# Optimization experiments

Measured on AMD Instinct MI355X. Metric: run time of the kernel, lower is better.

The kernel has to match this reference:

```python
"""One inference step of a 1-layer hybrid streaming encoder (parallel gated Conformer-conv + forgetting-attention mixers, SwiGLU FFN).

Inputs:
  x_prompt   (BATCH, SEQ, D_MODEL)          first SEQ frames of BATCH new streams (positions 0..SEQ-1)
  x_sample   (DEC_BATCH, DEC_SEQ, D_MODEL)  next DEC_SEQ frames of DEC_BATCH running streams (positions PAST_LEN..)
  cache_k    (DEPTH, DEC_BATCH, PAST_LEN, N_HEADS, HEAD_DIM)  forgetting-attention keys of past frames
  cache_v    (DEPTH, DEC_BATCH, PAST_LEN, N_HEADS, HEAD_DIM)  forgetting-attention values of past frames
  cache_logf (DEPTH, DEC_BATCH, PAST_LEN, N_HEADS)            per-row, per-head log forget value log f[j]
  state_conv (DEPTH, DEC_BATCH, CONV_WIDTH-1, D_CONV)         last 30 GLU outputs (depthwise-conv input rows)
  followed by the weights (per-layer weights carry a leading DEPTH axis).

Returns the tuple
  (y_prompt    (BATCH, SEQ, D_MODEL),
   y_sample    (DEC_BATCH, DEC_SEQ, D_MODEL),
   k_prompt    (DEPTH, BATCH, SEQ, N_HEADS, HEAD_DIM),
   v_prompt    (DEPTH, BATCH, SEQ, N_HEADS, HEAD_DIM),
   logf_prompt (DEPTH, BATCH, SEQ, N_HEADS),
   conv_prompt (DEPTH, BATCH, CONV_WIDTH-1, D_CONV),
   k_sample    (DEPTH, DEC_BATCH, DEC_SEQ, N_HEADS, HEAD_DIM),
   v_sample    (DEPTH, DEC_BATCH, DEC_SEQ, N_HEADS, HEAD_DIM),
   logf_sample (DEPTH, DEC_BATCH, DEC_SEQ, N_HEADS),
   conv_sample (DEPTH, DEC_BATCH, CONV_WIDTH-1, D_CONV))
"""
import jax, jax.numpy as jnp
from jax import lax

D_MODEL = 1024
BATCH = 4
SEQ = 4096
DEPTH = 1
DEC_BATCH = 16
DEC_SEQ = 32
PAST_LEN = 4096

N_HEADS = 8
HEAD_DIM = 64
D_ATTN = N_HEADS * HEAD_DIM
D_CONV = D_MODEL // 2
CONV_WIDTH = 31
D_FF = ((8 * D_MODEL // 3 + 255) // 256) * 256
Q_BLOCK = 128
RMS_EPS = 1e-6
LN_EPS = 1e-5
NEG = -1e30
D_IN = 2 * D_CONV + 3 * D_ATTN + N_HEADS + 2 * D_MODEL


def rmsnorm(x, g):
    xf = x.astype(jnp.float32)
    y = xf * lax.rsqrt(jnp.mean(xf * xf, axis=-1, keepdims=True) + RMS_EPS)
    return (y * g.astype(jnp.float32)).astype(x.dtype)


def layernorm(x, g, b):
    xf = x.astype(jnp.float32)
    mu = jnp.mean(xf, axis=-1, keepdims=True)
    var = jnp.mean(jnp.square(xf - mu), axis=-1, keepdims=True)
    y = (xf - mu) * lax.rsqrt(var + LN_EPS)
    return (y * g.astype(jnp.float32) + b.astype(jnp.float32)).astype(x.dtype)


def depthwise_causal(xpad, w_dw, b_dw):
    out = lax.conv_general_dilated(
        xpad, w_dw[:, None, :].astype(xpad.dtype), window_strides=(1,), padding='VALID',
        dimension_numbers=('NWC', 'WIO', 'NWC'), feature_group_count=D_CONV)
    return out + b_dw.astype(out.dtype)


def fox_block(q, k, v, cq, ck, q_pos, k_pos):
    s = jnp.einsum('bqhd,bkhd->bhqk', q.astype(jnp.float32), k.astype(jnp.float32)) * (HEAD_DIM ** -0.5)
    decay = jnp.transpose(cq, (0, 2, 1))[:, :, :, None] - jnp.transpose(ck, (0, 2, 1))[:, :, None, :]
    mask = k_pos[None, :] <= q_pos[:, None]
    s = jnp.where(mask[None, None], s + decay, NEG)
    p = jax.nn.softmax(s, axis=-1)
    return jnp.einsum('bhqk,bkhd->bqhd', p, v.astype(jnp.float32)).astype(v.dtype)


def fox_prompt(q, k, v, logf):
    B, S = q.shape[0], q.shape[1]
    c = jnp.cumsum(logf, axis=1)
    pos = jnp.arange(S)
    nb = S // Q_BLOCK
    qb = jnp.transpose(q.reshape(B, nb, Q_BLOCK, N_HEADS, HEAD_DIM), (1, 0, 2, 3, 4))
    cb = jnp.transpose(c.reshape(B, nb, Q_BLOCK, N_HEADS), (1, 0, 2, 3))
    pb = pos.reshape(nb, Q_BLOCK)
    out = lax.map(lambda a: fox_block(a[0], k, v, a[1], c, a[2], pos), (qb, cb, pb))
    return jnp.transpose(out, (1, 0, 2, 3, 4)).reshape(B, S, N_HEADS, HEAD_DIM)


def fox_sample(q, k, v, logf, cache_k, cache_v, cache_logf):
    P, T = cache_k.shape[1], q.shape[1]
    kk = jnp.concatenate([cache_k.astype(k.dtype), k], axis=1)
    vv = jnp.concatenate([cache_v.astype(v.dtype), v], axis=1)
    c = jnp.cumsum(jnp.concatenate([cache_logf.astype(jnp.float32), logf], axis=1), axis=1)
    k_pos = jnp.arange(P + T)
    q_pos = P + jnp.arange(T)
    return fox_block(q, kk, vv, c[:, P:], c, q_pos, k_pos)


def layer(x, conv_hist, attend, norm_mix_g, w_in, b_f, w_dw, b_dw, ln_g, ln_b,
          w_conv_pw, w_attn_o, w_out, norm_ffn_g, w_gate, w_up, w_down):
    B, T, _ = x.shape
    u = rmsnorm(x, norm_mix_g) @ w_in
    o = 2 * D_CONV
    glu_in = u[..., :o]
    q = u[..., o:o + D_ATTN].reshape(B, T, N_HEADS, HEAD_DIM); o += D_ATTN
    k = u[..., o:o + D_ATTN].reshape(B, T, N_HEADS, HEAD_DIM); o += D_ATTN
    v = u[..., o:o + D_ATTN].reshape(B, T, N_HEADS, HEAD_DIM); o += D_ATTN
    f_logit = u[..., o:o + N_HEADS]; o += N_HEADS
    g_conv = u[..., o:o + D_MODEL]; o += D_MODEL
    g_attn = u[..., o:o + D_MODEL]
    logf = jax.nn.log_sigmoid(f_logit.astype(jnp.float32) + b_f.astype(jnp.float32))

    a, gl = jnp.split(glu_in, 2, axis=-1)
    cu = a * jax.nn.sigmoid(gl)
    cpad = jnp.concatenate([conv_hist.astype(cu.dtype), cu], axis=1)
    new_hist = cpad[:, -(CONV_WIDTH - 1):]
    cy = jax.nn.silu(layernorm(depthwise_causal(cpad, w_dw, b_dw), ln_g, ln_b)) @ w_conv_pw

    ao = attend(q, k, v, logf).reshape(B, T, D_ATTN) @ w_attn_o

    mixed = jax.nn.sigmoid(g_conv) * cy + jax.nn.sigmoid(g_attn) * ao
    h = x + mixed @ w_out

    z = rmsnorm(h, norm_ffn_g)
    h = h + (jax.nn.silu(z @ w_gate) * (z @ w_up)) @ w_down
    return h, k, v, logf.astype(x.dtype), new_hist


def setup_inputs(seed: int = 0) -> dict:
    key = jax.random.key(seed)
    ks = jax.random.split(key, 24)
    L = DEPTH

    def nrm(k, shape, scale):
        return jax.random.normal(k, shape, jnp.float32) * scale

    return {
        "x_prompt": nrm(ks[0], (BATCH, SEQ, D_MODEL), 1.0),
        "x_sample": nrm(ks[1], (DEC_BATCH, DEC_SEQ, D_MODEL), 1.0),
        "cache_k": nrm(ks[2], (L, DEC_BATCH, PAST_LEN, N_HEADS, HEAD_DIM), 1.0),
        "cache_v": nrm(ks[3], (L, DEC_BATCH, PAST_LEN, N_HEADS, HEAD_DIM), 1.0),
        "cache_logf": jax.nn.log_sigmoid(nrm(ks[4], (L, DEC_BATCH, PAST_LEN, N_HEADS), 1.0) + 3.0),
        "state_conv": nrm(ks[5], (L, DEC_BATCH, CONV_WIDTH - 1, D_CONV), 1.0),
        "norm_mix_g": 1.0 + nrm(ks[6], (L, D_MODEL), 0.02),
        "w_in": nrm(ks[7], (L, D_MODEL, D_IN), D_MODEL ** -0.5),
        "b_f": jax.random.uniform(ks[8], (L, N_HEADS), jnp.float32, 1.0, 5.0),
        "w_dw": nrm(ks[9], (L, CONV_WIDTH, D_CONV), CONV_WIDTH ** -0.5),
        "b_dw": nrm(ks[10], (L, D_CONV), 0.02),
        "ln_g": 1.0 + nrm(ks[11], (L, D_CONV), 0.02),
        "ln_b": nrm(ks[12], (L, D_CONV), 0.02),
        "w_conv_pw": nrm(ks[13], (L, D_CONV, D_MODEL), D_CONV ** -0.5),
        "w_attn_o": nrm(ks[14], (L, D_ATTN, D_MODEL), D_ATTN ** -0.5),
        "w_out": nrm(ks[15], (L, D_MODEL, D_MODEL), D_MODEL ** -0.5),
        "norm_ffn_g": 1.0 + nrm(ks[16], (L, D_MODEL), 0.02),
        "w_gate": nrm(ks[17], (L, D_MODEL, D_FF), D_MODEL ** -0.5),
        "w_up": nrm(ks[18], (L, D_MODEL, D_FF), D_MODEL ** -0.5),
        "w_down": nrm(ks[19], (L, D_FF, D_MODEL), D_FF ** -0.5),
        "final_norm_g": 1.0 + nrm(ks[20], (D_MODEL,), 0.02),
    }


def reference(x_prompt, x_sample, cache_k, cache_v, cache_logf, state_conv,
              norm_mix_g, w_in, b_f, w_dw, b_dw, ln_g, ln_b, w_conv_pw, w_attn_o, w_out,
              norm_ffn_g, w_gate, w_up, w_down, final_norm_g):
    hp, hs = x_prompt, x_sample
    kp_l, vp_l, fp_l, cp_l = [], [], [], []
    ks_l, vs_l, fs_l, cs_l = [], [], [], []
    for l in range(DEPTH):
        wts = (norm_mix_g[l], w_in[l], b_f[l], w_dw[l], b_dw[l], ln_g[l], ln_b[l],
               w_conv_pw[l], w_attn_o[l], w_out[l], norm_ffn_g[l], w_gate[l], w_up[l], w_down[l])
        zero_hist = jnp.zeros((hp.shape[0], CONV_WIDTH - 1, D_CONV), hp.dtype)
        hp, kp, vp, fp, cp = layer(hp, zero_hist, fox_prompt, *wts)
        ck, cv, cf = cache_k[l], cache_v[l], cache_logf[l]
        attend_s = lambda q, k, v, lf: fox_sample(q, k, v, lf, ck, cv, cf)
        hs, ksn, vsn, fsn, csn = layer(hs, state_conv[l], attend_s, *wts)
        kp_l.append(kp); vp_l.append(vp); fp_l.append(fp); cp_l.append(cp)
        ks_l.append(ksn); vs_l.append(vsn); fs_l.append(fsn); cs_l.append(csn)
    y_prompt = rmsnorm(hp, final_norm_g)
    y_sample = rmsnorm(hs, final_norm_g)
    return (y_prompt, y_sample,
            jnp.stack(kp_l), jnp.stack(vp_l), jnp.stack(fp_l), jnp.stack(cp_l),
            jnp.stack(ks_l), jnp.stack(vs_l), jnp.stack(fs_l), jnp.stack(cs_l))
```

## Files before the change

### kernel.hip

```cpp
#include <hip/hip_runtime.h>
#include <hip/hip_cooperative_groups.h>
#include <cstdio>
#include <cstdint>
#include <cmath>
namespace cg = cooperative_groups;
constexpr int DM = 1024, MP = 16384, MS = 512, MT = MP + MS, SEQ = 4096, NH = 8, HD = 64, DA = 512, DC = 512, CW = 31, DFF = 2816, DIN = 4616, PAST = 4096, DB = 16, DS = 32;
constexpr int NIN = 4608, NGU = 2 * DFF;
constexpr size_t OFF_Y = 0, OFF_KP = (size_t)MT * DM, OFF_VP = OFF_KP + (size_t)MP * DA, OFF_LFP = OFF_VP + (size_t)MP * DA, OFF_CVP = OFF_LFP + (size_t)MP * NH,
                 OFF_KS = OFF_CVP + (size_t)4 * 30 * DC, OFF_VS = OFF_KS + (size_t)MS * DA, OFF_LFS = OFF_VS + (size_t)MS * DA, OFF_CVS = OFF_LFS + (size_t)MS * NH, OUT_TOTAL = OFF_CVS + (size_t)DB * 30 * DC;
static_assert(OUT_TOTAL == 35045376, "output size");
constexpr float LOG2E = 1.4426950408889634f;
constexpr float QSCALE = 0.125f * LOG2E;
#define N_LAUNCHES 1
namespace pg8 {
#define PG8_LAS __attribute__((address_space(3)))
typedef unsigned short bf16_t;
typedef short bf16x8 __attribute__((ext_vector_type(8)));
typedef float f32x4 __attribute__((ext_vector_type(4)));
typedef unsigned u32x4 __attribute__((ext_vector_type(4)));
constexpr int BM = 256, BK = 64, HALF = 128, HTB = HALF * BK * 2  , STAGE_BYTES = 8 * HTB, NXCD = 8, WGM = 8;

__host__ __device__ __forceinline__ int lds_byte(int r, int c) { const int st = (r >> 4) * 2 + (c >> 5), rr = r & 15, cc = c & 31, ob = rr * 64 + cc * 2; return st * 1024 + (ob ^ (((ob >> 9) & 1) << 5)); }
__host__ __device__ __forceinline__ void stage_rc(int b, int& R, int& C) { const int st = b / 1024, sb = b % 1024, swz = sb ^ (((sb >> 9) & 1) << 5); R = (st >> 1) * 16 + swz / 64; C = (st & 1) * 32 + (swz % 64) / 2; }
__host__ __device__ __forceinline__ int perm32(int rho) { const int n = rho >> 4, i = rho & 15; return 8 * (i >> 2) + 4 * n + (i & 3); }
// ... 253 lines not shown
#pragma unroll
                for (int bj = 0; bj < 2; ++bj) {
                    f32x4 r0, r1; unpack8(*(const u32x4*)(HB + ro + bj * HALF), r0, r1);
                    const f32x4 h0 = acc[ai][bj][m][0] + r0, h1 = acc[ai][bj][m][1] + r1;
                    *(f32x4*)(Y + ro + bj * HALF) = h0; *(f32x4*)(Y + ro + bj * HALF + 4) = h1;
                    ss += (h0[0] * h0[0] + h0[1] * h0[1]) + (h0[2] * h0[2] + h0[3] * h0[3]) + (h1[0] * h1[0] + h1[1] * h1[1]) + (h1[2] * h1[2] + h1[3] * h1[3]); }
                ss += __shfl_xor(ss, 16); ss += __shfl_xor(ss, 32);
                if (fq == 0) SS[(size_t)row * 16 + u.pn * 4 + wc] = ss;
            }
    }
};
}
#define LAS __attribute__((address_space(3)))
typedef unsigned short bf16;
typedef LAS unsigned char* ldsp;
typedef __attribute__((ext_vector_type(8))) short bf16x8;
typedef __attribute__((ext_vector_type(4))) short s16x4;
typedef __attribute__((ext_vector_type(16))) float f32x16;
typedef __attribute__((ext_vector_type(4))) float f32x4;
typedef __attribute__((ext_vector_type(4))) unsigned u32x4;
typedef __attribute__((ext_vector_type(2))) unsigned u32x2;
constexpr int NWAVES = 8, NTHREADS = 512;
constexpr int LDS_BYTES = 147456;
constexpr int LDS_QW = 137216;
constexpr int LDS_XB = 137232;
constexpr size_t CTL_BAR_BYTE = 16384, CTL_ZERO_BYTES = 65536;

__device__ __forceinline__ float wave_sum(float v) {
#pragma unroll
    for (int o = 1; o < 64; o <<= 1) v += __shfl_xor(v, o);
    return v;
}
__device__ __forceinline__ float bf2f(unsigned short b) { return __uint_as_float((unsigned)b << 16); }
__device__ __forceinline__ unsigned cvtpk(float lo, float hi) { return pg8::cvt_pk_bf16(lo, hi); }
#define BLOCK_BAR() asm volatile("s_waitcnt vmcnt(0) lgkmcnt(0)\n\ts_barrier" ::: "memory")
#define XB_TMO      128
#define XB_XCNT(j)  (256  + 64 * (j))
#define XB_XSUB(j)  (1280 + 64 * (j))
#define XB_XGEN(j)  (2304 + 64 * (j))
#define XB_TOP      3328
#define XB_TOPGEN   3392
#define XCD_BAR_WORDS 3456
#define XB_SPIN_CAP (1u << 18)

__device__ __forceinline__ unsigned xb_ld(unsigned* p)              { return __hip_atomic_load(p, __ATOMIC_RELAXED, __HIP_MEMORY_SCOPE_AGENT); }
__device__ __forceinline__ unsigned xb_add(unsigned* p, unsigned v) { return __hip_atomic_fetch_add(p, v, __ATOMIC_RELAXED, __HIP_MEMORY_SCOPE_AGENT); }
__device__ __forceinline__ unsigned xb_xcc_id() { return (unsigned)__builtin_amdgcn_s_getreg((3 << 11) | 20) & 0xFu; }
#define XB_SPIN(cond, bar) do { unsigned _sp = 0; while (cond) { __builtin_amdgcn_s_sleep(1); \
// ... 39 lines not shown
            const unsigned og = xb_add(&bar[XB_TOP], 1u);
            const unsigned tg = og / nx;
            if (og + 1u == (tg + 1u) * nx) xb_add(&bar[XB_TOPGEN], 1u);
            else XB_SPIN(xb_ld(&bar[XB_TOPGEN]) == tg, bar);
            __builtin_amdgcn_fence(__ATOMIC_ACQUIRE, "agent");
            xb_add(&bar[XB_XGEN(b.x)], 1u);
            asm volatile("s_waitcnt vmcnt(0)" ::: "memory");
        } else {
            XB_SPIN(xb_ld(&bar[XB_XGEN(b.x)]) == gen, bar);
            __builtin_amdgcn_fence(__ATOMIC_ACQUIRE, "agent");
            asm volatile("s_waitcnt vmcnt(0)" ::: "memory");
        }
    }
    __syncthreads();
}


constexpr size_t MiB = 1u << 20;
constexpr size_t WS_CTL = 0, WS_WIN = 1 * MiB, WS_WPW = 10 * MiB, WS_WAO = 11 * MiB, WS_WOUT = 12 * MiB, WS_WGU = 14 * MiB, WS_WDN = 25 * MiB, WS_RSTD = 31 * MiB,
                 WS_SS = 32 * MiB, WS_SS2 = 34 * MiB, WS_CBP = 36 * MiB, WS_CBS = 37 * MiB, WS_XB = 40 * MiB, WS_CU = 73 * MiB, WS_Q = 90 * MiB, WS_K = 107 * MiB, WS_V = 124 * MiB,
                 WS_GC = 141 * MiB, WS_GA = 174 * MiB, WS_CS = 207 * MiB, WS_AO = 224 * MiB, WS_MIX = 241 * MiB, WS_H = 274 * MiB, WS_HB = 340 * MiB, WS_ACT = 373 * MiB, WS_END = 464 * MiB;
constexpr int CBS_PITCH = 4160;

struct Args { const float* in[21]; float* out; unsigned char* ws; int ph_lo, ph_hi; };

__device__ __forceinline__ void transpose_item(const float* W, int N, int K, int src_col0, int k0, bf16* WT, int dst_row0, const float* gk, LAS float* scr, int lane) {
#pragma unroll 8
    for (int i = 0; i < 32; ++i) { const int kk = 2 * i + (lane >> 5); const float g = gk ? gk[k0 + kk] : 1.0f; scr[kk * 33 + (lane & 31)] = W[(size_t)(k0 + kk) * N + src_col0 + (lane & 31)] * g; }
    asm volatile("s_waitcnt lgkmcnt(0)" ::: "memory");
    const int c = lane & 7;
#pragma unroll
    for (int j = 0; j < 4; ++j) { const int n = (lane >> 3) + 8 * j; const LAS float* s = scr + (8 * c) * 33 + n;
        u32x4 o; o.x = cvtpk(s[0 * 33], s[1 * 33]); o.y = cvtpk(s[2 * 33], s[3 * 33]); o.z = cvtpk(s[4 * 33], s[5 * 33]); o.w = cvtpk(s[6 * 33], s[7 * 33]);
        *(u32x4*)(WT + (size_t)(dst_row0 + n) * K + k0 + 8 * c) = o; }
    asm volatile("s_waitcnt lgkmcnt(0)" ::: "memory");
}

__device__ __forceinline__ void p0_prologue(const Args& a, ldsp lds, int wave, int lane) {
    unsigned char* ws = a.ws;
    const int gw = blockIdx.x * NWAVES + wave, NGW = gridDim.x * NWAVES;
    if (blockIdx.x == 0 && threadIdx.x == 0) __hip_atomic_store((unsigned*)(ws + WS_CTL), 0u, __ATOMIC_RELAXED, __HIP_MEMORY_SCOPE_AGENT);
    LAS float* gwf = (LAS float*)lds;
    { const float* win = a.in[7]; const float* g = a.in[6];
      for (int e = threadIdx.x; e < 8 * DM; e += NTHREADS) { const int k = e >> 3, h = e & 7; gwf[h * DM + k] = win[(size_t)k * DIN + 2560 + h] * g[k]; } }
    LAS float* scr = (LAS float*)(lds + 32768 + wave * 8448);
    constexpr int I_IN = (DM / 64) * (NIN / 32), I_PW = (DC / 64) * (DM / 32), I_AO = (DA / 64) * (DM / 32), I_OUT = (DM / 64) * (DM / 32), I_GU = (DM / 64) * (NGU / 32), I_DN = (DFF / 64) * (DM / 32);
    constexpr int NITEMS = I_IN + I_PW + I_AO + I_OUT + I_GU + I_DN;
    for (int it = gw; it < NITEMS; it += NGW) {
        int r = it;
        if (r < I_IN) { const int nblk = NIN / 32, kb = r / nblk, nb = r % nblk, n = 32 * nb; int src;
            if (n < 1024) { const int pn = n >> 8, rr = n & 255; src = rr < 128 ? 128 * pn + rr : 512 + 128 * pn + (rr - 128); } else if (n < 2560) src = n; else src = n + 8;
            transpose_item(a.in[7], DIN, DM, src, 64 * kb, (bf16*)(ws + WS_WIN), n, a.in[6], scr, lane); continue; } r -= I_IN;
        if (r < I_PW) { const int nblk = DM / 32, kb = r / nblk, nb = r % nblk; transpose_item(a.in[13], DM, DC, 32 * nb, 64 * kb, (bf16*)(ws + WS_WPW), 32 * nb, nullptr, scr, lane); continue; } r -= I_PW;
        if (r < I_AO) { const int nblk = DM / 32, kb = r / nblk, nb = r % nblk; transpose_item(a.in[14], DM, DA, 32 * nb, 64 * kb, (bf16*)(ws + WS_WAO), 32 * nb, nullptr, scr, lane); continue; } r -= I_AO;
        if (r < I_OUT) { const int nblk = DM / 32, kb = r / nblk, nb = r % nblk; transpose_item(a.in[15], DM, DM, 32 * nb, 64 * kb, (bf16*)(ws + WS_WOUT), 32 * nb, nullptr, scr, lane); continue; } r -= I_OUT;
        if (r < I_GU) { const int nblk = NGU / 32, kb = r / nblk, nb = r % nblk, n = 32 * nb, pn = n >> 8, rr = n & 255;
// ... 9 lines not shown
        f32x4 v[4]; float s = 0.f;
#pragma unroll
        for (int j = 0; j < 4; ++j) { v[j] = xr[64 * j]; s += (v[j].x * v[j].x + v[j].y * v[j].y) + (v[j].z * v[j].z + v[j].w * v[j].w); }
        const float rs = 1.0f / sqrtf(wave_sum(s) * (1.0f / DM) + 1e-6f);
        unsigned long long* o8 = (unsigned long long*)(XB + (size_t)m * DM) + lane;
#pragma unroll
        for (int j = 0; j < 4; ++j) o8[64 * j] = (unsigned long long)cvtpk(v[j].x, v[j].y) | ((unsigned long long)cvtpk(v[j].z, v[j].w) << 32);
        float f[8];
#pragma unroll
        for (int h = 0; h < 8; ++h) { float acc = 0.f;
#pragma unroll
            for (int j = 0; j < 4; ++j) { const f32x4 w = *(const LAS f32x4*)(gwf + h * DM + 4 * lane + 256 * j); acc += (v[j].x * w.x + v[j].y * w.y) + (v[j].z * w.z + v[j].w * w.w); }
            f[h] = wave_sum(acc); }
        float fl = f[0];
#pragma unroll
        for (int h = 1; h < 8; ++h) fl = (lane == h) ? f[h] : fl;
        if (lane == 0) rstd[m] = rs;
        if (lane < 8) { const float z = fl * rs + bfv[lane]; const float lf = fminf(z, 0.f) - log1pf(expf(-fabsf(z)));
            float* dst = (m < MP) ? a.out + OFF_LFP + (size_t)m * NH + lane : a.out + OFF_LFS + (size_t)(m - MP) * NH + lane; *dst = lf; }
    }
}

__device__ __forceinline__ void cumsum_phase(const Args& a, int wave, int lane) {
    const int gw = blockIdx.x * NWAVES + wave;
    if (gw >= 160) return;
    unsigned char* ws = a.ws;
    const float* src; float* dst; const float* extra = nullptr;
    if (gw < 32) { const int b = gw >> 3, h = gw & 7; src = a.out + OFF_LFP + (size_t)b * SEQ * NH + h; dst = (float*)(ws + WS_CBP) + (size_t)gw * SEQ; }
    else { const int s = gw - 32, b = s >> 3, h = s & 7; src = a.in[4] + (size_t)b * PAST * NH + h; dst = (float*)(ws + WS_CBS) + (size_t)s * CBS_PITCH; extra = a.out + OFF_LFS + (size_t)b * DS * NH + h; }
    const float* p = src + (size_t)lane * 64 * NH;
    float tot = 0.f;
    for (int i = 0; i < 64; ++i) tot += p[i * NH];
    float incl = tot;
#pragma unroll
    for (int o = 1; o < 64; o <<= 1) { const float t = __shfl_up(incl, o); if (lane >= o) incl += t; }
    float run = incl - tot;
    for (int i = 0; i < 64; ++i) { run += p[i * NH]; dst[lane * 64 + i] = -run * LOG2E; }
    if (extra) {
        const float total = __shfl(incl, 63);
        float v = (lane < 32) ? extra[lane * NH] : 0.f; float ic = v;
#pragma unroll
        for (int o = 1; o < 64; o <<= 1) { const float t = __shfl_up(ic, o); if (lane >= o) ic += t; }
        dst[PAST + lane] = (lane < 32) ? -(total + ic) * LOG2E : 0.f;
    }
}

namespace att {
__device__ __forceinline__ int crow(int r, int hi) { return (r & 3) + 8 * (r >> 2) + 4 * hi; }
#define SBAR() __builtin_amdgcn_sched_barrier(0)
__device__ __forceinline__ void qkt(f32x16& p0, f32x16& p1, const LAS unsigned char* Kslot, const bf16x8* qr, int r32, int hi) {
    const LAS unsigned char* kb = Kslot + hi * 1024 + r32 * 16;
    f32x16 z = {};
#pragma unroll
    for (int d0 = 0; d0 < 4; ++d0) {
        const bf16x8 b0 = *(const LAS bf16x8*)(kb + d0 * 2048), b1 = *(const LAS bf16x8*)(kb + d0 * 2048 + 512);
        if (d0 == 0) { p0 = __builtin_amdgcn_mfma_f32_32x32x16_bf16(b0, qr[0], z, 0, 0, 0); p1 = __builtin_amdgcn_mfma_f32_32x32x16_bf16(b1, qr[0], z, 0, 0, 0); }
        else { p0 = __builtin_amdgcn_mfma_f32_32x32x16_bf16(b0, qr[d0], p0, 0, 0, 0); p1 = __builtin_amdgcn_mfma_f32_32x32x16_bf16(b1, qr[d0], p1, 0, 0, 0); } }
}
__device__ __forceinline__ void pv(f32x16* o, int vb, bf16x8 pa0, bf16x8 pa1, bf16x8 pa2, bf16x8 pa3) {
#pragma unroll
    for (int d0 = 0; d0 < 2; ++d0) { s16x4 lo[4], hi[4];
#pragma unroll
        for (int ks = 0; ks < 4; ++ks) {
// ... 28 lines not shown
    const float rm = rowmax(p0, p1);
    const float mn = fmaxf(m_run, rm), f = __builtin_amdgcn_exp2f(m_run - mn); m_run = mn;
    float s = 0.f;
#pragma unroll
    for (int r = 0; r < 16; ++r) { p0[r] = __builtin_amdgcn_exp2f(p0[r] - mn); p1[r] = __builtin_amdgcn_exp2f(p1[r] - mn); s += p0[r] + p1[r]; }
    l_run = l_run * f + s;
    if (hi == 0) wsf[r32] = f;
    asm volatile("s_waitcnt lgkmcnt(0)" ::: "memory");
#pragma unroll
    for (int i = 0; i < 4; ++i) { const f32x4 fv = *(const LAS f32x4*)(wsf + 8 * i + 4 * hi);
#pragma unroll
        for (int j = 0; j < 4; ++j) { o[0][4 * i + j] *= fv[j]; o[1][4 * i + j] *= fv[j]; } }
#pragma unroll
    for (int j = 0; j < 4; ++j) { pw0[j] = cvtpk(p0[2 * j], p0[2 * j + 1]); pw1[j] = cvtpk(p0[8 + 2 * j], p0[9 + 2 * j]); pw2[j] = cvtpk(p1[2 * j], p1[2 * j + 1]); pw3[j] = cvtpk(p1[8 + 2 * j], p1[9 + 2 * j]); }
}
__device__ __forceinline__ void tile_core(const LAS unsigned char* Kslot, int vb, const LAS float* bs, const bf16x8* qr, bool mask, int koff, int qrel, int r32, int hi,
                                          float& m_run, float& l_run, f32x16* o, LAS float* wsf) {
    u32x4 pw0, pw1, pw2, pw3;
    tile_a(Kslot, bs, qr, mask, koff, qrel, r32, hi, m_run, l_run, o, wsf, pw0, pw1, pw2, pw3);
    pv(o, vb, __builtin_bit_cast(bf16x8, pw0), __builtin_bit_cast(bf16x8, pw1), __builtin_bit_cast(bf16x8, pw2), __builtin_bit_cast(bf16x8, pw3));
}
__device__ __forceinline__ int vbase(int lane, int hi) { return ((lane >> 4) & 1) * 32 + (lane & 3) * 8 + (4 * hi + ((lane & 15) >> 2)) * 64; }

constexpr int PL_K = 0, PL_V = 16384, PL_B = 32768, PL_WS = 33280, PL_OST = 36864;
__device__ __forceinline__ void prompt_unit(int b, int h, int qb, const bf16* Q, const bf16* K, const bf16* V, const float* CB, bf16* O, ldsp lds) {
    int tid_ = threadIdx.x; asm volatile("" : "+v"(tid_));
    const int tid = tid_, lane = tid & 63, r32 = lane & 31, hi = lane >> 5; const int wid = __builtin_amdgcn_readfirstlane(tid >> 6);
    const size_t rowbase = (size_t)b * SEQ; const int q0 = qb * 256;
    const bf16* Qw = Q + (rowbase + q0 + wid * 32) * DA + h * HD;
    const bf16* Kh = K + rowbase * DA + h * HD; const bf16* Vh = V + rowbase * DA + h * HD;
    const float* cb = CB + (size_t)(b * NH + h) * SEQ;
    const bf16* ksrc = Kh + (size_t)lane * DA + wid * 8;
    const bf16* vsrc = Vh + (size_t)(16 * (wid & 3) + (lane >> 2)) * DA + (wid >> 2) * 32 + (lane & 3) * 8;
    const int NT = (q0 + 256) / 64;
#define DMA_TILE(t, slot) do { \
        __builtin_amdgcn_global_load_lds((const unsigned*)(ksrc + (size_t)(t) * 64 * DA), (LAS unsigned*)(lds + PL_K + (slot) * 8192 + wid * 1024), 16, 0, 0); \
        __builtin_amdgcn_global_load_lds((const unsigned*)(vsrc + (size_t)(t) * 64 * DA), (LAS unsigned*)(lds + PL_V + (slot) * 8192 + wid * 1024), 16, 0, 0); \
        if (wid == 0) __builtin_amdgcn_global_load_lds((const unsigned*)(cb + (t) * 64 + lane), (LAS unsigned*)(lds + PL_B + (slot) * 256), 4, 0, 0); } while (0)
    DMA_TILE(0, 0);
    bf16x8 qr[4];
#pragma unroll
    for (int d0 = 0; d0 < 4; ++d0) qr[d0] = *(const bf16x8*)(Qw + (size_t)r32 * DA + d0 * 16 + hi * 8);
    float m_run = -1e30f, l_run = 0.f; f32x16 o[2]; o[0] = f32x16{}; o[1] = f32x16{};
    LAS float* wsf = (LAS float*)(lds + PL_WS + wid * 256);
    const int lds0 = (int)(unsigned)(uintptr_t)lds;
    const int vb0 = lds0 + PL_V + vbase(lane, hi);
    const int qrel = wid * 32 + r32;
    for (int t = 0; t < NT; ++t) {
        BLOCK_BAR();
        const int slot = t & 1;
        if (t + 1 < NT) DMA_TILE(t + 1, slot ^ 1);
        const int jb = t - (NT - 4);
        if (jb < 0 || 64 * jb <= wid * 32 + 31)
            tile_core(lds + PL_K + slot * 8192, vb0 + slot * 8192, (const LAS float*)(lds + PL_B + slot * 256), qr, jb >= 0, 64 * jb, qrel, r32, hi, m_run, l_run, o, wsf);
    }
#undef DMA_TILE
    { auto rr = __builtin_amdgcn_permlane32_swap(__float_as_uint(l_run), __float_as_uint(l_run), false, false); l_run = __uint_as_float(rr[0]) + __uint_as_float(rr[1]); }
    if (hi == 0) wsf[32 + r32] = l_run;
    asm volatile("s_waitcnt lgkmcnt(0)" ::: "memory");
    float rli[16];
#pragma unroll
    for (int r = 0; r < 16; ++r) rli[r] = 1.0f / wsf[32 + crow(r, hi)];
    bf16* Ow = O + (rowbase + q0 + wid * 32) * DA + h * HD;
    { LAS bf16* stg = (LAS bf16*)(lds + PL_OST + wid * 4096);
#pragma unroll
      for (int r = 0; r < 16; ++r) { const int orow = crow(r, hi);
#pragma unroll
          for (int d0 = 0; d0 < 2; ++d0) { const float v = o[d0][r] * rli[r]; stg[orow * 64 + d0 * 32 + r32] = (bf16)(cvtpk(v, v) & 0xffffu); } }
      asm volatile("s_waitcnt lgkmcnt(0)" ::: "memory");
#pragma unroll
      for (int i = 0; i < 4; ++i) { const int row = i * 8 + (lane >> 3), ch = lane & 7; const u32x4 v = *(const LAS u32x4*)(stg + row * 64 + ch * 8); *(u32x4*)(Ow + (size_t)row * DA + ch * 8) = v; } }
    BLOCK_BAR();
}

constexpr int SL_B = 131072, SL_WS = 133120, SL_M = 135168, SL_L = 136192;
__device__ __forceinline__ void sample_unit(int b, int h, const Args& a, ldsp lds) {
    int tid_ = threadIdx.x; asm volatile("" : "+v"(tid_));
    const int tid = tid_, lane = tid & 63, r32 = lane & 31, hi = lane >> 5; const int wid = __builtin_amdgcn_readfirstlane(tid >> 6);
    unsigned char* ws = a.ws;
// ... 65 lines not shown
    for (int w = 0; w < 8; ++w) L += Lw[w * 32 + r32] * __builtin_amdgcn_exp2f(Mw[w * 32 + r32] - M);
    const float g = __builtin_amdgcn_exp2f(m_run - M) / L;
    if (hi == 0) wsf[r32] = g;
    asm volatile("s_waitcnt lgkmcnt(0)" ::: "memory");
    LAS float* OW = (LAS float*)Kw;
#pragma unroll
    for (int r = 0; r < 16; ++r) { const int q = crow(r, hi); const float gg = wsf[q];
#pragma unroll
        for (int d0 = 0; d0 < 2; ++d0) OW[q * 64 + d0 * 32 + r32] = o[d0][r] * gg; }
    BLOCK_BAR();
    { const int q = tid >> 4, d = (tid & 15) * 4; f32x4 acc = {0.f, 0.f, 0.f, 0.f};
#pragma unroll
      for (int w = 0; w < 8; ++w) acc += *(const LAS f32x4*)(lds + w * 16384 + (q * 64 + d) * 4);
      u32x2 wv; wv.x = cvtpk(acc.x, acc.y); wv.y = cvtpk(acc.z, acc.w); *(u32x2*)(O + (srow + q) * DA + h * HD + d) = wv; }
    BLOCK_BAR();
}
#undef SBAR
}

__device__ __forceinline__ void conv_unit(int u, const Args& a, ldsp lds) {
    int tid_ = threadIdx.x; asm volatile("" : "+v"(tid_));
    const int tid = tid_, lane = tid & 63; const int wid = __builtin_amdgcn_readfirstlane(tid >> 6);
    unsigned char* ws = a.ws; const bf16* CU = (const bf16*)(ws + WS_CU); bf16* CS = (bf16*)(ws + WS_CS);
    const int row0 = 32 * u, ch = tid;
    const float* wdw = a.in[9]; const float* bdw = a.in[10]; const float* lng = a.in[11]; const float* lnb = a.in[12];
    asm volatile("" : "+s"(wdw), "+s"(bdw), "+s"(lng), "+s"(lnb));
    float w[CW];
#pragma unroll
    for (int j = 0; j < CW; ++j) w[j] = wdw[j * DC + ch];
    const float bias = bdw[ch];
    float in[62];
    if (row0 < MP) { const bool first = (row0 & (SEQ - 1)) == 0;
#pragma unroll
        for (int i = 0; i < 62; ++i) { float v = 0.f; if (!(first && i < 30)) v = bf2f(CU[(size_t)(row0 - 30 + i) * DC + ch]); in[i] = v; } }
    else { const int b = (row0 - MP) >> 5; const float* st = a.in[5] + (size_t)b * 30 * DC + ch;
#pragma unroll
        for (int i = 0; i < 30; ++i) in[i] = st[(size_t)i * DC];
#pragma unroll
        for (int i = 30; i < 62; ++i) in[i] = bf2f(CU[(size_t)(row0 - 30 + i) * DC + ch]); }
    LAS float* Y = (LAS float*)lds;
#pragma unroll
    for (int r = 0; r < 32; ++r) { float acc = bias;
#pragma unroll
        for (int j = 0; j < CW; ++j) acc += w[j] * in[r + j];
        Y[r * DC + ch] = acc; }
    BLOCK_BAR();
    const float* lg = lng + 8 * lane; const float* lb = lnb + 8 * lane;
    const f32x4 g0 = *(const f32x4*)lg, g1 = *(const f32x4*)(lg + 4), b0 = *(const f32x4*)lb, b1 = *(const f32x4*)(lb + 4);
#pragma unroll
    for (int rr = 0; rr < 4; ++rr) { const int r = wid * 4 + rr;
        f32x4 v0 = *(const LAS f32x4*)(Y + r * DC + 8 * lane), v1 = *(const LAS f32x4*)(Y + r * DC + 8 * lane + 4);
        const float mean = wave_sum((v0.x + v0.y) + (v0.z + v0.w) + (v1.x + v1.y) + (v1.z + v1.w)) * (1.0f / DC);
        v0 = v0 - mean; v1 = v1 - mean;
        const float var = wave_sum((v0.x * v0.x + v0.y * v0.y) + (v0.z * v0.z + v0.w * v0.w) + (v1.x * v1.x + v1.y * v1.y) + (v1.z * v1.z + v1.w * v1.w)) * (1.0f / DC);
        const float rs = 1.0f / sqrtf(var + 1e-5f);
        f32x4 y0 = v0 * rs * g0 + b0, y1 = v1 * rs * g1 + b1;
        y0 = y0 * pg8::sigm4(y0); y1 = y1 * pg8::sigm4(y1);
        *(u32x4*)(CS + (size_t)(row0 + r) * DC + 8 * lane) = pg8::pack8(y0, y1); }
    BLOCK_BAR();
}

constexpr int NU_SAMPLE = DB * NH, NU_PROMPT = 4 * NH * 16, NU_CONV = MT / 32, NU_TOTAL = NU_SAMPLE + NU_PROMPT + NU_CONV;
__device__ __forceinline__ void queue_phase(const Args& a, ldsp lds) {
    unsigned char* ws = a.ws; unsigned* ctr = (unsigned*)(ws + WS_CTL);
    volatile LAS unsigned* qw = (volatile LAS unsigned*)(lds + LDS_QW);
    for (;;) {
        if (threadIdx.x == 0) qw[0] = __hip_atomic_fetch_add(ctr, 1u, __ATOMIC_RELAXED, __HIP_MEMORY_SCOPE_AGENT);
        __syncthreads();
        const int id = (int)qw[0];
        __syncthreads();
        if (id >= NU_TOTAL) break;
        if (id < NU_SAMPLE) att::sample_unit(id >> 3, id & 7, a, lds);
        else if (id < NU_SAMPLE + NU_PROMPT) { const int j = id - NU_SAMPLE, qb = 15 - (j >> 5), bh = j & 31;
            att::prompt_unit(bh >> 3, bh & 7, qb, (const bf16*)(ws + WS_Q), (const bf16*)(ws + WS_K), (const bf16*)(ws + WS_V), (const float*)(ws + WS_CBP), (bf16*)(ws + WS_AO), lds); }
        else conv_unit(id - NU_SAMPLE - NU_PROMPT, a, lds);
    }
}

constexpr int SG_PITCH = 68;
template <int K> __device__ __forceinline__ void sg_accum(const bf16* A, const bf16* Bt, int row0, int col0, int wave, int lane, f32x4 (&acc)[2][4]) {
    const int fr = lane & 15, fq = lane >> 4;
    const bf16* ap = A + (size_t)(row0 + fr) * K + 8 * fq; const bf16* bp = Bt + (size_t)(col0 + fr) * K + 8 * fq;
#pragma unroll 2
    for (int ks = wave; ks < K / 32; ks += 8) {
        bf16x8 av[2], bv[4];
#pragma unroll
        for (int mi = 0; mi < 2; ++mi) av[mi] = *(const bf16x8*)(ap + (size_t)mi * 16 * K + ks * 32);
#pragma unroll
        for (int ni = 0; ni < 4; ++ni) bv[ni] = *(const bf16x8*)(bp + (size_t)ni * 16 * K + ks * 32);
#pragma unroll
        for (int mi = 0; mi < 2; ++mi)
#pragma unroll
            for (int ni = 0; ni < 4; ++ni) acc[mi][ni] = __builtin_amdgcn_mfma_f32_16x16x32_bf16(bv[ni], av[mi], acc[mi][ni], 0, 0, 0);
    }
}
__device__ __forceinline__ f32x4 sg_reduce(ldsp lds, const f32x4 (&acc)[2][4], int wave, int lane, int tid) {
    const int fr = lane & 15, fq = lane >> 4;
    LAS float* R = (LAS float*)lds + wave * (32 * SG_PITCH);
// ... 164 lines not shown
#undef IN
#undef SEAM
}

#ifndef N_LAUNCHES
#define N_LAUNCHES 1
#endif
extern "C" void kernel_launch(void* const* d_in, const int* in_sizes, int n_in, void* d_out, int out_size, void* d_ws, size_t ws_size, hipStream_t stream) {
    static int grid = 0;
    if (grid == 0) {
        if (n_in != 21 || (size_t)out_size != OUT_TOTAL || ws_size < WS_END) { fprintf(stderr, "kernel_launch: unexpected shapes (n_in %d out %d ws %zu)\n", n_in, out_size, ws_size); grid = -1; return; }
        int dev = 0, cus = 0, per_cu = 0;
        hipGetDevice(&dev); hipDeviceGetAttribute(&cus, hipDeviceAttributeMultiprocessorCount, dev);
        hipFuncSetAttribute((const void*)fwd_kernel, hipFuncAttributeMaxDynamicSharedMemorySize, LDS_BYTES);
        hipOccupancyMaxActiveBlocksPerMultiprocessor(&per_cu, (const void*)fwd_kernel, NTHREADS, LDS_BYTES);
        (void)hipGetLastError();
        if (per_cu < 1) fprintf(stderr, "kernel_launch: occupancy query says %d blocks per CU\n", per_cu);
        grid = cus > 0 ? cus : 256;
    }
    if (grid < 0) return;
    if (hipMemsetAsync((char*)d_ws + WS_CTL, 0, CTL_ZERO_BYTES, stream) != hipSuccess) { fprintf(stderr, "kernel_launch: memset failed\n"); return; }
    Args a{};
    for (int i = 0; i < 21; ++i) a.in[i] = (const float*)d_in[i];
    a.out = (float*)d_out; a.ws = (unsigned char*)d_ws;
#if N_LAUNCHES == 1
    a.ph_lo = 0; a.ph_hi = NPHASE;
    void* args[] = {&a};
    hipError_t e = hipLaunchCooperativeKernel((const void*)fwd_kernel, dim3(grid), dim3(NTHREADS), args, LDS_BYTES, stream);
    if (e != hipSuccess) fprintf(stderr, "cooperative launch failed: %s (grid %d)\n", hipGetErrorString(e), grid);
#else
    for (int p = 0; p < NPHASE; ++p) { a.ph_lo = p; a.ph_hi = p + 1; hipLaunchKernelGGL(fwd_kernel, dim3(grid), dim3(NTHREADS), LDS_BYTES, stream, a); }
#endif
}
```

Measured before the change: 961.6 us.

## Restructure conv, prompt attention tiling, cumsum and weight transpose loads

Prompt attention now processes two 64-key tiles per barrier step, using a fused step2 path with double-size LDS buffers, to halve barrier and softmax-rescale overhead on unmasked tiles. The depthwise conv unit stages weights and bf16 inputs in LDS and computes with a vectorised sliding register window instead of per-thread 62-element register arrays. The cumsum and weight-transpose loops batch their global loads into registers before use, and cumsum is moved to the last blocks of the grid. A qmask/probe path for timing repeated phases is also added. These changes raise LDS use and register pressure.

```diff
diff --git a/kernel.hip b/kernel.hip
--- a/kernel.hip
+++ b/kernel.hip
@@ -299,8 +299,8 @@
 typedef __attribute__((ext_vector_type(2))) unsigned u32x2;
 constexpr int NWAVES = 8, NTHREADS = 512;
 constexpr int LDS_BYTES = 147456;
-constexpr int LDS_QW = 137216;
-constexpr int LDS_XB = 137232;
+constexpr int LDS_QW = 147200;
+constexpr int LDS_XB = 147216;
 constexpr size_t CTL_BAR_BYTE = 16384, CTL_ZERO_BYTES = 65536;
 
 __device__ __forceinline__ float wave_sum(float v) {
@@ -386,16 +386,22 @@
                  WS_GC = 141 * MiB, WS_GA = 174 * MiB, WS_CS = 207 * MiB, WS_AO = 224 * MiB, WS_MIX = 241 * MiB, WS_H = 274 * MiB, WS_HB = 340 * MiB, WS_ACT = 373 * MiB, WS_END = 464 * MiB;
 constexpr int CBS_PITCH = 4160;
 
-struct Args { const float* in[21]; float* out; unsigned char* ws; int ph_lo, ph_hi; };
+struct Args { const float* in[21]; float* out; unsigned char* ws; int ph_lo, ph_hi, qmask, pad; };
 
 __device__ __forceinline__ void transpose_item(const float* W, int N, int K, int src_col0, int k0, bf16* WT, int dst_row0, const float* gk, LAS float* scr, int lane) {
-#pragma unroll 8
-    for (int i = 0; i < 32; ++i) { const int kk = 2 * i + (lane >> 5); const float g = gk ? gk[k0 + kk] : 1.0f; scr[kk * 33 + (lane & 31)] = W[(size_t)(k0 + kk) * N + src_col0 + (lane & 31)] * g; }
+    float tmp[32];
+    const float* wp = W + (size_t)(k0 + (lane >> 5)) * N + src_col0 + (lane & 31);
+#pragma unroll
+    for (int i = 0; i < 32; ++i) tmp[i] = wp[(size_t)(2 * i) * N];
+    const int c = lane & 7;
+    f32x4 g0 = {1.f, 1.f, 1.f, 1.f}, g1 = g0;
+    if (gk) { g0 = *(const f32x4*)(gk + k0 + 8 * c); g1 = *(const f32x4*)(gk + k0 + 8 * c + 4); }
+#pragma unroll
+    for (int i = 0; i < 32; ++i) scr[(2 * i + (lane >> 5)) * 33 + (lane & 31)] = tmp[i];
     asm volatile("s_waitcnt lgkmcnt(0)" ::: "memory");
-    const int c = lane & 7;
 #pragma unroll
     for (int j = 0; j < 4; ++j) { const int n = (lane >> 3) + 8 * j; const LAS float* s = scr + (8 * c) * 33 + n;
-        u32x4 o; o.x = cvtpk(s[0 * 33], s[1 * 33]); o.y = cvtpk(s[2 * 33], s[3 * 33]); o.z = cvtpk(s[4 * 33], s[5 * 33]); o.w = cvtpk(s[6 * 33], s[7 * 33]);
+        u32x4 o; o.x = cvtpk(s[0 * 33] * g0[0], s[1 * 33] * g0[1]); o.y = cvtpk(s[2 * 33] * g0[2], s[3 * 33] * g0[3]); o.z = cvtpk(s[4 * 33] * g1[0], s[5 * 33] * g1[1]); o.w = cvtpk(s[6 * 33] * g1[2], s[7 * 33] * g1[3]);
         *(u32x4*)(WT + (size_t)(dst_row0 + n) * K + k0 + 8 * c) = o; }
     asm volatile("s_waitcnt lgkmcnt(0)" ::: "memory");
 }
@@ -451,23 +457,28 @@
 }
 
 __device__ __forceinline__ void cumsum_phase(const Args& a, int wave, int lane) {
-    const int gw = blockIdx.x * NWAVES + wave;
-    if (gw >= 160) return;
+    const int gw = ((int)blockIdx.x - ((int)gridDim.x - 20)) * NWAVES + wave;
+    if (gw < 0 || gw >= 160) return;
     unsigned char* ws = a.ws;
     const float* src; float* dst; const float* extra = nullptr;
     if (gw < 32) { const int b = gw >> 3, h = gw & 7; src = a.out + OFF_LFP + (size_t)b * SEQ * NH + h; dst = (float*)(ws + WS_CBP) + (size_t)gw * SEQ; }
     else { const int s = gw - 32, b = s >> 3, h = s & 7; src = a.in[4] + (size_t)b * PAST * NH + h; dst = (float*)(ws + WS_CBS) + (size_t)s * CBS_PITCH; extra = a.out + OFF_LFS + (size_t)b * DS * NH + h; }
     const float* p = src + (size_t)lane * 64 * NH;
+    float v[64];
+#pragma unroll
+    for (int i = 0; i < 64; ++i) v[i] = p[i * NH];
     float tot = 0.f;
-    for (int i = 0; i < 64; ++i) tot += p[i * NH];
+#pragma unroll
+    for (int i = 0; i < 64; ++i) tot += v[i];
     float incl = tot;
 #pragma unroll
     for (int o = 1; o < 64; o <<= 1) { const float t = __shfl_up(incl, o); if (lane >= o) incl += t; }
     float run = incl - tot;
-    for (int i = 0; i < 64; ++i) { run += p[i * NH]; dst[lane * 64 + i] = -run * LOG2E; }
+#pragma unroll
+    for (int i = 0; i < 64; ++i) { run += v[i]; dst[lane * 64 + i] = -run * LOG2E; }
     if (extra) {
         const float total = __shfl(incl, 63);
-        float v = (lane < 32) ? extra[lane * NH] : 0.f; float ic = v;
+        float x = (lane < 32) ? extra[lane * NH] : 0.f; float ic = x;
 #pragma unroll
         for (int o = 1; o < 64; o <<= 1) { const float t = __shfl_up(ic, o); if (lane >= o) ic += t; }
         dst[PAST + lane] = (lane < 32) ? -(total + ic) * LOG2E : 0.f;
@@ -542,7 +553,56 @@
 }
 __device__ __forceinline__ int vbase(int lane, int hi) { return ((lane >> 4) & 1) * 32 + (lane & 3) * 8 + (4 * hi + ((lane & 15) >> 2)) * 64; }
 
-constexpr int PL_K = 0, PL_V = 16384, PL_B = 32768, PL_WS = 33280, PL_OST = 36864;
+__device__ __forceinline__ void qkt_b(f32x16& p0, f32x16& p1, const LAS unsigned char* Kslot, const LAS float* bs, const bf16x8* qr, int r32, int hi) {
+    const LAS unsigned char* kb = Kslot + hi * 1024 + r32 * 16;
+    f32x16 c0, c1;
+#pragma unroll
+    for (int i = 0; i < 4; ++i) { const f32x4 b0 = *(const LAS f32x4*)(bs + 8 * i + 4 * hi), b1 = *(const LAS f32x4*)(bs + 32 + 8 * i + 4 * hi);
+#pragma unroll
+        for (int j = 0; j < 4; ++j) { c0[4 * i + j] = b0[j]; c1[4 * i + j] = b1[j]; } }
+#pragma unroll
+    for (int d0 = 0; d0 < 4; ++d0) {
+        const bf16x8 b0 = *(const LAS bf16x8*)(kb + d0 * 2048), b1 = *(const LAS bf16x8*)(kb + d0 * 2048 + 512);
+        if (d0 == 0) { p0 = __builtin_amdgcn_mfma_f32_32x32x16_bf16(b0, qr[0], c0, 0, 0, 0); p1 = __builtin_amdgcn_mfma_f32_32x32x16_bf16(b1, qr[0], c1, 0, 0, 0); }
+        else { p0 = __builtin_amdgcn_mfma_f32_32x32x16_bf16(b0, qr[d0], p0, 0, 0, 0); p1 = __builtin_amdgcn_mfma_f32_32x32x16_bf16(b1, qr[d0], p1, 0, 0, 0); } }
+}
+__device__ __forceinline__ float max16x2(const f32x16& p0, const f32x16& p1) {
+    float m0 = fmaxf(fmaxf(p0[0], p0[1]), p1[0]), m1 = fmaxf(fmaxf(p0[2], p0[3]), p1[1]);
+    m0 = fmaxf(fmaxf(m0, p1[2]), p1[3]);
+#pragma unroll
+    for (int r = 4; r < 16; r += 4) { m0 = fmaxf(fmaxf(m0, p0[r]), p0[r + 1]); m1 = fmaxf(fmaxf(m1, p0[r + 2]), p0[r + 3]); m0 = fmaxf(fmaxf(m0, p1[r]), p1[r + 1]); m1 = fmaxf(fmaxf(m1, p1[r + 2]), p1[r + 3]); }
+    return fmaxf(m0, m1);
+}
+__device__ __forceinline__ void step2(const LAS unsigned char* K0, int vb, const LAS float* bs, const bf16x8* qr, int r32, int hi, float& m_run, float& l_run, f32x16* o, LAS float* wsf) {
+    f32x16 a0, a1, b0, b1;
+    qkt_b(a0, a1, K0, bs, qr, r32, hi); qkt_b(b0, b1, K0 + 8192, bs + 64, qr, r32, hi);
+    float m = fmaxf(max16x2(a0, a1), max16x2(b0, b1));
+    { auto rr = __builtin_amdgcn_permlane32_swap(__float_as_uint(m), __float_as_uint(m), false, false); m = fmaxf(__uint_as_float(rr[0]), __uint_as_float(rr[1])); }
+    const float mn = fmaxf(m_run, m), f = __builtin_amdgcn_exp2f(m_run - mn); m_run = mn;
+    float s0 = 0.f, s1 = 0.f;
+#pragma unroll
+    for (int r = 0; r < 16; ++r) { a0[r] = __builtin_amdgcn_exp2f(a0[r] - mn); a1[r] = __builtin_amdgcn_exp2f(a1[r] - mn); s0 += a0[r]; s1 += a1[r]; }
+#pragma unroll
+    for (int r = 0; r < 16; ++r) { b0[r] = __builtin_amdgcn_exp2f(b0[r] - mn); b1[r] = __builtin_amdgcn_exp2f(b1[r] - mn); s0 += b0[r]; s1 += b1[r]; }
+    l_run = l_run * f + (s0 + s1);
+    if (__any(f != 1.0f)) {
+        if (hi == 0) wsf[r32] = f;
+        asm volatile("s_waitcnt lgkmcnt(0)" ::: "memory");
+#pragma unroll
+        for (int i = 0; i < 4; ++i) { const f32x4 fv = *(const LAS f32x4*)(wsf + 8 * i + 4 * hi);
+#pragma unroll
+            for (int j = 0; j < 4; ++j) { o[0][4 * i + j] *= fv[j]; o[1][4 * i + j] *= fv[j]; } }
+    }
+    u32x4 pw0, pw1, pw2, pw3;
+#pragma unroll
+    for (int j = 0; j < 4; ++j) { pw0[j] = cvtpk(a0[2 * j], a0[2 * j + 1]); pw1[j] = cvtpk(a0[8 + 2 * j], a0[9 + 2 * j]); pw2[j] = cvtpk(a1[2 * j], a1[2 * j + 1]); pw3[j] = cvtpk(a1[8 + 2 * j], a1[9 + 2 * j]); }
+    pv(o, vb, __builtin_bit_cast(bf16x8, pw0), __builtin_bit_cast(bf16x8, pw1), __builtin_bit_cast(bf16x8, pw2), __builtin_bit_cast(bf16x8, pw3));
+#pragma unroll
+    for (int j = 0; j < 4; ++j) { pw0[j] = cvtpk(b0[2 * j], b0[2 * j + 1]); pw1[j] = cvtpk(b0[8 + 2 * j], b0[9 + 2 * j]); pw2[j] = cvtpk(b1[2 * j], b1[2 * j + 1]); pw3[j] = cvtpk(b1[8 + 2 * j], b1[9 + 2 * j]); }
+    pv(o, vb + 8192, __builtin_bit_cast(bf16x8, pw0), __builtin_bit_cast(bf16x8, pw1), __builtin_bit_cast(bf16x8, pw2), __builtin_bit_cast(bf16x8, pw3));
+}
+
+constexpr int PL_K = 0, PL_V = 32768, PL_B = 65536, PL_WS = 66560, PL_OST = 69632;
 __device__ __forceinline__ void prompt_unit(int b, int h, int qb, const bf16* Q, const bf16* K, const bf16* V, const float* CB, bf16* O, ldsp lds) {
     int tid_ = threadIdx.x; asm volatile("" : "+v"(tid_));
     const int tid = tid_, lane = tid & 63, r32 = lane & 31, hi = lane >> 5; const int wid = __builtin_amdgcn_readfirstlane(tid >> 6);
@@ -552,12 +612,12 @@
     const float* cb = CB + (size_t)(b * NH + h) * SEQ;
     const bf16* ksrc = Kh + (size_t)lane * DA + wid * 8;
     const bf16* vsrc = Vh + (size_t)(16 * (wid & 3) + (lane >> 2)) * DA + (wid >> 2) * 32 + (lane & 3) * 8;
-    const int NT = (q0 + 256) / 64;
-#define DMA_TILE(t, slot) do { \
-        __builtin_amdgcn_global_load_lds((const unsigned*)(ksrc + (size_t)(t) * 64 * DA), (LAS unsigned*)(lds + PL_K + (slot) * 8192 + wid * 1024), 16, 0, 0); \
-        __builtin_amdgcn_global_load_lds((const unsigned*)(vsrc + (size_t)(t) * 64 * DA), (LAS unsigned*)(lds + PL_V + (slot) * 8192 + wid * 1024), 16, 0, 0); \
-        if (wid == 0) __builtin_amdgcn_global_load_lds((const unsigned*)(cb + (t) * 64 + lane), (LAS unsigned*)(lds + PL_B + (slot) * 256), 4, 0, 0); } while (0)
-    DMA_TILE(0, 0);
+    const int NT2 = (q0 + 256) / 128;
+#define DMA_STEP(t, slot) do { _Pragma("unroll") for (int sub_ = 0; sub_ < 2; ++sub_) { \
+        __builtin_amdgcn_global_load_lds((const unsigned*)(ksrc + (size_t)(2 * (t) + sub_) * 64 * DA), (LAS unsigned*)(lds + PL_K + (slot) * 16384 + sub_ * 8192 + wid * 1024), 16, 0, 0); \
+        __builtin_amdgcn_global_load_lds((const unsigned*)(vsrc + (size_t)(2 * (t) + sub_) * 64 * DA), (LAS unsigned*)(lds + PL_V + (slot) * 16384 + sub_ * 8192 + wid * 1024), 16, 0, 0); } \
+        if (wid < 2) __builtin_amdgcn_global_load_lds((const unsigned*)(cb + (2 * (t) + wid) * 64 + lane), (LAS unsigned*)(lds + PL_B + (slot) * 512 + wid * 256), 4, 0, 0); } while (0)
+    DMA_STEP(0, 0);
     bf16x8 qr[4];
 #pragma unroll
     for (int d0 = 0; d0 < 4; ++d0) qr[d0] = *(const bf16x8*)(Qw + (size_t)r32 * DA + d0 * 16 + hi * 8);
@@ -566,15 +626,20 @@
     const int lds0 = (int)(unsigned)(uintptr_t)lds;
     const int vb0 = lds0 + PL_V + vbase(lane, hi);
     const int qrel = wid * 32 + r32;
-    for (int t = 0; t < NT; ++t) {
+    for (int t = 0; t < NT2; ++t) {
         BLOCK_BAR();
         const int slot = t & 1;
-        if (t + 1 < NT) DMA_TILE(t + 1, slot ^ 1);
-        const int jb = t - (NT - 4);
-        if (jb < 0 || 64 * jb <= wid * 32 + 31)
-            tile_core(lds + PL_K + slot * 8192, vb0 + slot * 8192, (const LAS float*)(lds + PL_B + slot * 256), qr, jb >= 0, 64 * jb, qrel, r32, hi, m_run, l_run, o, wsf);
-    }
-#undef DMA_TILE
+        if (t + 1 < NT2) DMA_STEP(t + 1, slot ^ 1);
+        const int jb2 = t - (NT2 - 2);
+        if (jb2 < 0) step2(lds + PL_K + slot * 16384, vb0 + slot * 16384, (const LAS float*)(lds + PL_B + slot * 512), qr, r32, hi, m_run, l_run, o, wsf);
+        else {
+#pragma unroll
+            for (int sub = 0; sub < 2; ++sub) { const int js = 2 * jb2 + sub;
+                if (64 * js <= wid * 32 + 31)
+                    tile_core(lds + PL_K + slot * 16384 + sub * 8192, vb0 + slot * 16384 + sub * 8192, (const LAS float*)(lds + PL_B + slot * 512 + sub * 256), qr, true, 64 * js, qrel, r32, hi, m_run, l_run, o, wsf); }
+        }
+    }
+#undef DMA_STEP
     { auto rr = __builtin_amdgcn_permlane32_swap(__float_as_uint(l_run), __float_as_uint(l_run), false, false); l_run = __uint_as_float(rr[0]) + __uint_as_float(rr[1]); }
     if (hi == 0) wsf[32 + r32] = l_run;
     asm volatile("s_waitcnt lgkmcnt(0)" ::: "memory");
@@ -686,41 +751,51 @@
     int tid_ = threadIdx.x; asm volatile("" : "+v"(tid_));
     const int tid = tid_, lane = tid & 63; const int wid = __builtin_amdgcn_readfirstlane(tid >> 6);
     unsigned char* ws = a.ws; const bf16* CU = (const bf16*)(ws + WS_CU); bf16* CS = (bf16*)(ws + WS_CS);
-    const int row0 = 32 * u, ch = tid;
     const float* wdw = a.in[9]; const float* bdw = a.in[10]; const float* lng = a.in[11]; const float* lnb = a.in[12];
     asm volatile("" : "+s"(wdw), "+s"(bdw), "+s"(lng), "+s"(lnb));
-    float w[CW];
-#pragma unroll
-    for (int j = 0; j < CW; ++j) w[j] = wdw[j * DC + ch];
-    const float bias = bdw[ch];
-    float in[62];
-    if (row0 < MP) { const bool first = (row0 & (SEQ - 1)) == 0;
-#pragma unroll
-        for (int i = 0; i < 62; ++i) { float v = 0.f; if (!(first && i < 30)) v = bf2f(CU[(size_t)(row0 - 30 + i) * DC + ch]); in[i] = v; } }
-    else { const int b = (row0 - MP) >> 5; const float* st = a.in[5] + (size_t)b * 30 * DC + ch;
-#pragma unroll
-        for (int i = 0; i < 30; ++i) in[i] = st[(size_t)i * DC];
-#pragma unroll
-        for (int i = 30; i < 62; ++i) in[i] = bf2f(CU[(size_t)(row0 - 30 + i) * DC + ch]); }
-    LAS float* Y = (LAS float*)lds;
-#pragma unroll
-    for (int r = 0; r < 32; ++r) { float acc = bias;
-#pragma unroll
-        for (int j = 0; j < CW; ++j) acc += w[j] * in[r + j];
-        Y[r * DC + ch] = acc; }
+    const int row0 = 32 * u, rw = row0 + 4 * wid, cA = 4 * lane, cB = 256 + 4 * lane;
+    LAS f32x4* W4 = (LAS f32x4*)lds;
+    for (int e = tid; e < (CW + 6) * (DC / 4); e += NTHREADS) { const int j = (e >> 7) - 3; f32x4 v = {0.f, 0.f, 0.f, 0.f}; if (j >= 0 && j < CW) v = ((const f32x4*)wdw)[e - 3 * (DC / 4)]; W4[e] = v; }
+    constexpr int XOFF = (CW + 6) * DC * 4;
+    LAS u32x4* X4 = (LAS u32x4*)(lds + XOFF);
+    if (row0 < MP) { const int t0 = (row0 & (SEQ - 1)) - 30;
+        for (int e = tid; e < 62 * 64; e += NTHREADS) { const int r = e >> 6; u32x4 v = {0u, 0u, 0u, 0u};
+            if (t0 + r >= 0) v = *(const u32x4*)(CU + (size_t)(row0 - 30 + r) * DC + (e & 63) * 8);
+            X4[e] = v; } }
+    else { const int b = (row0 - MP) >> 5; const float* st = a.in[5] + (size_t)b * 30 * DC;
+        for (int e = tid; e < 62 * 64; e += NTHREADS) { const int r = e >> 6; u32x4 v;
+            if (r >= 30) v = *(const u32x4*)(CU + (size_t)(row0 - 30 + r) * DC + (e & 63) * 8);
+            else { const float* p = st + (size_t)r * DC + (e & 63) * 8; v = pg8::pack8(*(const f32x4*)p, *(const f32x4*)(p + 4)); }
+            X4[e] = v; } }
+    const f32x4 biasA = *(const f32x4*)(bdw + cA), biasB = *(const f32x4*)(bdw + cB);
+    f32x4 accA[4], accB[4], wA[4], wB[4];
+#pragma unroll
+    for (int r = 0; r < 4; ++r) { accA[r] = biasA; accB[r] = biasB; wA[r] = (f32x4){0.f, 0.f, 0.f, 0.f}; wB[r] = wA[r]; }
     BLOCK_BAR();
-    const float* lg = lng + 8 * lane; const float* lb = lnb + 8 * lane;
-    const f32x4 g0 = *(const f32x4*)lg, g1 = *(const f32x4*)(lg + 4), b0 = *(const f32x4*)lb, b1 = *(const f32x4*)(lb + 4);
-#pragma unroll
-    for (int rr = 0; rr < 4; ++rr) { const int r = wid * 4 + rr;
-        f32x4 v0 = *(const LAS f32x4*)(Y + r * DC + 8 * lane), v1 = *(const LAS f32x4*)(Y + r * DC + 8 * lane + 4);
+    const LAS unsigned char* xrow = lds + XOFF + (4 * wid) * 1024;
+#pragma unroll 4
+    for (int i = 0; i < 34; ++i) {
+        wA[0] = W4[(i + 3) * (DC / 4) + lane]; wB[0] = W4[(i + 3) * (DC / 4) + 64 + lane];
+        const u32x2 xa = *(const LAS u32x2*)(xrow + i * 1024 + cA * 2), xb = *(const LAS u32x2*)(xrow + i * 1024 + cB * 2);
+        f32x4 fa, fb;
+        fa[0] = __uint_as_float(xa.x << 16); fa[1] = __uint_as_float(xa.x & 0xffff0000u); fa[2] = __uint_as_float(xa.y << 16); fa[3] = __uint_as_float(xa.y & 0xffff0000u);
+        fb[0] = __uint_as_float(xb.x << 16); fb[1] = __uint_as_float(xb.x & 0xffff0000u); fb[2] = __uint_as_float(xb.y << 16); fb[3] = __uint_as_float(xb.y & 0xffff0000u);
+#pragma unroll
+        for (int r = 0; r < 4; ++r) { accA[r] += wA[r] * fa; accB[r] += wB[r] * fb; }
+        wA[3] = wA[2]; wA[2] = wA[1]; wA[1] = wA[0]; wB[3] = wB[2]; wB[2] = wB[1]; wB[1] = wB[0];
+    }
+    const f32x4 gA = *(const f32x4*)(lng + cA), gB = *(const f32x4*)(lng + cB), bA = *(const f32x4*)(lnb + cA), bB = *(const f32x4*)(lnb + cB);
+#pragma unroll
+    for (int r = 0; r < 4; ++r) {
+        f32x4 v0 = accA[r], v1 = accB[r];
         const float mean = wave_sum((v0.x + v0.y) + (v0.z + v0.w) + (v1.x + v1.y) + (v1.z + v1.w)) * (1.0f / DC);
         v0 = v0 - mean; v1 = v1 - mean;
         const float var = wave_sum((v0.x * v0.x + v0.y * v0.y) + (v0.z * v0.z + v0.w * v0.w) + (v1.x * v1.x + v1.y * v1.y) + (v1.z * v1.z + v1.w * v1.w)) * (1.0f / DC);
         const float rs = 1.0f / sqrtf(var + 1e-5f);
-        f32x4 y0 = v0 * rs * g0 + b0, y1 = v1 * rs * g1 + b1;
+        f32x4 y0 = v0 * rs * gA + bA, y1 = v1 * rs * gB + bB;
         y0 = y0 * pg8::sigm4(y0); y1 = y1 * pg8::sigm4(y1);
-        *(u32x4*)(CS + (size_t)(row0 + r) * DC + 8 * lane) = pg8::pack8(y0, y1); }
+        bf16* o = CS + (size_t)(rw + r) * DC;
+        *(u32x2*)(o + cA) = (u32x2){cvtpk(y0[0], y0[1]), cvtpk(y0[2], y0[3])}; *(u32x2*)(o + cB) = (u32x2){cvtpk(y1[0], y1[1]), cvtpk(y1[2], y1[3])}; }
     BLOCK_BAR();
 }
 
@@ -734,10 +809,10 @@
         const int id = (int)qw[0];
         __syncthreads();
         if (id >= NU_TOTAL) break;
-        if (id < NU_SAMPLE) att::sample_unit(id >> 3, id & 7, a, lds);
-        else if (id < NU_SAMPLE + NU_PROMPT) { const int j = id - NU_SAMPLE, qb = 15 - (j >> 5), bh = j & 31;
-            att::prompt_unit(bh >> 3, bh & 7, qb, (const bf16*)(ws + WS_Q), (const bf16*)(ws + WS_K), (const bf16*)(ws + WS_V), (const float*)(ws + WS_CBP), (bf16*)(ws + WS_AO), lds); }
-        else conv_unit(id - NU_SAMPLE - NU_PROMPT, a, lds);
+        if (id < NU_SAMPLE) { if (a.qmask & 1) att::sample_unit(id >> 3, id & 7, a, lds); }
+        else if (id < NU_SAMPLE + NU_PROMPT) { if (a.qmask & 2) { const int j = id - NU_SAMPLE, qb = 15 - (j >> 5), bh = j & 31;
+            att::prompt_unit(bh >> 3, bh & 7, qb, (const bf16*)(ws + WS_Q), (const bf16*)(ws + WS_K), (const bf16*)(ws + WS_V), (const float*)(ws + WS_CBP), (bf16*)(ws + WS_AO), lds); } }
+        else if (a.qmask & 4) conv_unit(id - NU_SAMPLE - NU_PROMPT, a, lds);
     }
 }
 
@@ -948,13 +1023,21 @@
     if (hipMemsetAsync((char*)d_ws + WS_CTL, 0, CTL_ZERO_BYTES, stream) != hipSuccess) { fprintf(stderr, "kernel_launch: memset failed\n"); return; }
     Args a{};
     for (int i = 0; i < 21; ++i) a.in[i] = (const float*)d_in[i];
-    a.out = (float*)d_out; a.ws = (unsigned char*)d_ws;
+    a.out = (float*)d_out; a.ws = (unsigned char*)d_ws; a.qmask = 7;
 #if N_LAUNCHES == 1
     a.ph_lo = 0; a.ph_hi = NPHASE;
     void* args[] = {&a};
     hipError_t e = hipLaunchCooperativeKernel((const void*)fwd_kernel, dim3(grid), dim3(NTHREADS), args, LDS_BYTES, stream);
     if (e != hipSuccess) fprintf(stderr, "cooperative launch failed: %s (grid %d)\n", hipGetErrorString(e), grid);
 #else
-    for (int p = 0; p < NPHASE; ++p) { a.ph_lo = p; a.ph_hi = p + 1; hipLaunchKernelGGL(fwd_kernel, dim3(grid), dim3(NTHREADS), LDS_BYTES, stream, a); }
-#endif
-}
+    for (int p = 0; p < NPHASE; ++p) { a.ph_lo = p; a.ph_hi = p + 1; a.qmask = 7; hipLaunchKernelGGL(fwd_kernel, dim3(grid), dim3(NTHREADS), LDS_BYTES, stream, a);
+#ifdef PROBE_REPEAT
+        if (p == PROBE_REPEAT) { (void)hipMemsetAsync((char*)d_ws + WS_CTL, 0, CTL_ZERO_BYTES, stream);
+#ifdef PROBE_QMASK
+            a.qmask = PROBE_QMASK;
+#endif
+            hipLaunchKernelGGL(fwd_kernel, dim3(grid), dim3(NTHREADS), LDS_BYTES, stream, a); }
+#endif
+    }
+#endif
+}
```

Measured after the change: 855.9 us. -11.0%, faster.
